# Kernel optimization log

Measured on AMD Instinct MI355X. Metric: run time of the kernel, lower is better.

## Reference

```python
"""Hybrid decoder trunk: DEPTH residual layers over a causal token sequence.

Even layers: one combined input projection feeding two parallel head groups,
  (A) differential attention (4 heads, two softmax maps per head, learned lambda,
      T5 relative-position bias shared by all layers) and
  (B) causal multi-scale pooling (4 channel groups, trailing windows 2/4/8/16,
      cumulative-sum mean minus the token, per-group linear map, per-channel scale);
  outputs concatenated into one output projection.
Odd layers: short gated convolution y = W_out(B * conv3(C * h)).
Every layer: mixer sub-layer, cross-attention into 256 memory tokens (4 heads),
squared-ReLU MLP; pre-RMSNorm before each sub-layer, plain residual adds,
one final RMSNorm.

Inputs: x (BATCH, SEQ, D_MODEL), mem (BATCH, 256, D_MODEL), weights.
Output: (BATCH, SEQ, D_MODEL).
"""
import math
import jax, jax.numpy as jnp
from jax import lax

D_MODEL = 1024
BATCH = 16
SEQ = 4096
DEPTH = 4

N_MEM = 256
A_HEADS = 4
A_QK_DIM = 64
A_V_DIM = 2 * A_QK_DIM
A_QK_COLS = A_HEADS * 2 * A_QK_DIM
A_WIDTH = A_HEADS * A_V_DIM
POOL_WINDOWS = (2, 4, 8, 16)
POOL_GROUPS = len(POOL_WINDOWS)
POOL_GROUP_DIM = (D_MODEL // 2) // POOL_GROUPS
POOL_WIDTH = POOL_GROUPS * POOL_GROUP_DIM
EVEN_IN = 2 * A_QK_COLS + A_WIDTH + POOL_WIDTH
EVEN_MIX = A_WIDTH + POOL_WIDTH
CONV_WIDTH = 3
CONV_DIM = D_MODEL
X_HEADS = 4
X_HEAD_DIM = D_MODEL // X_HEADS
D_FF = 4 * D_MODEL
REL_BUCKETS = 32
REL_MAX_EXACT = REL_BUCKETS // 2
REL_MAX_DIST = 128
Q_BLOCK = 128
N_EVEN = (DEPTH + 1) // 2
N_ODD = DEPTH // 2
EPS = 1e-6


def rms_norm(x, g):
    xf = x.astype(jnp.float32)
    y = xf * lax.rsqrt(jnp.mean(xf * xf, axis=-1, keepdims=True) + EPS)
    return (y * g.astype(jnp.float32)).astype(x.dtype)


def t5_bucket(n):
    small = n < REL_MAX_EXACT
    nf = jnp.maximum(n, 1).astype(jnp.float32)
    large = REL_MAX_EXACT + (jnp.log(nf / REL_MAX_EXACT)
                             / math.log(REL_MAX_DIST / REL_MAX_EXACT)
                             * (REL_BUCKETS - REL_MAX_EXACT)).astype(jnp.int32)
    large = jnp.minimum(large, REL_BUCKETS - 1)
    return jnp.where(small, n, large)


def diff_attention(q1, q2, k1, k2, v, lam, bias_dist):
    B, S = q1.shape[0], q1.shape[1]
    nb = S // Q_BLOCK
    scale = A_QK_DIM ** -0.5
    qb1 = q1.reshape(B, nb, Q_BLOCK, A_HEADS, A_QK_DIM).transpose(1, 0, 2, 3, 4)
    qb2 = q2.reshape(B, nb, Q_BLOCK, A_HEADS, A_QK_DIM).transpose(1, 0, 2, 3, 4)
    starts = jnp.arange(nb, dtype=jnp.int32) * Q_BLOCK
    kpos = jnp.arange(S, dtype=jnp.int32)

    def block(args):
        qa, qc, start = args
        qpos = start + jnp.arange(Q_BLOCK, dtype=jnp.int32)
        dist = qpos[:, None] - kpos[None, :]
        causal = dist >= 0
        bias = bias_dist[:, jnp.clip(dist, 0, S - 1)]

        def probs(q, k):
            s = jnp.einsum('bqhd,bkhd->bhqk', q, k).astype(jnp.float32) * scale + bias
            s = jnp.where(causal, s, -jnp.inf)
            return jax.nn.softmax(s, axis=-1)

        a = probs(qa, k1) - lam * probs(qc, k2)
        return jnp.einsum('bhqk,bkhd->bqhd', a.astype(v.dtype), v)

    out = lax.map(block, (qb1, qb2, starts))
    return out.transpose(1, 0, 2, 3, 4).reshape(B, S, A_HEADS, A_V_DIM)


def multi_scale_pool(u, pool_w, pool_scale):
    B, S = u.shape[0], u.shape[1]
    ug = u.reshape(B, S, POOL_GROUPS, POOL_GROUP_DIM).astype(jnp.float32)
    c = jnp.concatenate([jnp.zeros((B, 1, POOL_GROUPS, POOL_GROUP_DIM), jnp.float32),
                         jnp.cumsum(ug, axis=1)], axis=1)
    t = jnp.arange(S, dtype=jnp.int32)
    pooled = []
    for gi, w in enumerate(POOL_WINDOWS):
        cg = c[:, :, gi]
        cp = jnp.concatenate([jnp.zeros((B, w - 1, POOL_GROUP_DIM), jnp.float32), cg], axis=1)
        win_sum = cg[:, 1:] - cp[:, :S]
        count = jnp.minimum(t + 1, w).astype(jnp.float32)[None, :, None]
        pooled.append(win_sum / count - ug[:, :, gi])
    p = jnp.stack(pooled, axis=2).astype(u.dtype)
    y = jnp.einsum('bsgc,gcd->bsgd', p, pool_w) * pool_scale.reshape(POOL_GROUPS, POOL_GROUP_DIM)
    return y.reshape(B, S, POOL_WIDTH)


def even_mixer(h, w_in, w_out, lq1, lk1, lq2, lk2, subln_g, pool_w, pool_scale,
               bias_dist, lambda_init):
    B, S = h.shape[0], h.shape[1]
    proj = h @ w_in
    q = proj[..., :A_QK_COLS].reshape(B, S, A_HEADS, 2, A_QK_DIM)
    k = proj[..., A_QK_COLS:2 * A_QK_COLS].reshape(B, S, A_HEADS, 2, A_QK_DIM)
    v = proj[..., 2 * A_QK_COLS:2 * A_QK_COLS + A_WIDTH].reshape(B, S, A_HEADS, A_V_DIM)
    u = proj[..., 2 * A_QK_COLS + A_WIDTH:]
    lam = (jnp.exp(jnp.sum(lq1.astype(jnp.float32) * lk1.astype(jnp.float32)))
           - jnp.exp(jnp.sum(lq2.astype(jnp.float32) * lk2.astype(jnp.float32)))
           + lambda_init)
    o = diff_attention(q[..., 0, :], q[..., 1, :], k[..., 0, :], k[..., 1, :], v, lam, bias_dist)
    o = (rms_norm(o, subln_g) * (1.0 - lambda_init)).reshape(B, S, A_WIDTH)
    y = multi_scale_pool(u, pool_w, pool_scale)
    return jnp.concatenate([o, y], axis=-1) @ w_out


def odd_mixer(h, w_in, conv_w, w_out):
    S = h.shape[1]
    proj = h @ w_in
    b_gate = proj[..., :CONV_DIM]
    c_gate = proj[..., CONV_DIM:2 * CONV_DIM]
    z = c_gate * proj[..., 2 * CONV_DIM:]
    zp = jnp.pad(z, ((0, 0), (CONV_WIDTH - 1, 0), (0, 0)))
    y = zp[:, 0:S] * conv_w[0]
    for tap in range(1, CONV_WIDTH):
        y = y + zp[:, tap:tap + S] * conv_w[tap]
    return (b_gate * y) @ w_out


def cross_attention(h, mem_n, wq, wkv, wo):
    B, S = h.shape[0], h.shape[1]
    M = mem_n.shape[1]
    q = (h @ wq).reshape(B, S, X_HEADS, X_HEAD_DIM)
    kv = (mem_n @ wkv).reshape(B, M, 2, X_HEADS, X_HEAD_DIM)
    s = jnp.einsum('bshd,bmhd->bhsm', q, kv[:, :, 0]).astype(jnp.float32) * X_HEAD_DIM ** -0.5
    p = jax.nn.softmax(s, axis=-1)
    o = jnp.einsum('bhsm,bmhd->bshd', p.astype(h.dtype), kv[:, :, 1]).reshape(B, S, D_MODEL)
    return o @ wo


def sq_relu_mlp(h, w1, w2):
    a = jax.nn.relu(h @ w1)
    return (a * a) @ w2


def setup_inputs(seed: int = 0) -> dict:
    key = jax.random.key(seed)
    ks = iter(jax.random.split(key, 32))
    f32 = jnp.float32

    def nrm(shape, scale):
        return jax.random.normal(next(ks), shape, f32) * scale

    def gain(shape):
        return 1.0 + nrm(shape, 0.02)

    return {
        "x": nrm((BATCH, SEQ, D_MODEL), 1.0),
        "mem": nrm((BATCH, N_MEM, D_MODEL), 1.0),
        "rel_bias": nrm((REL_BUCKETS, A_HEADS), 0.5),
        "mem_norm_g": gain((D_MODEL,)),
        "norm_mix_g": gain((DEPTH, D_MODEL)),
        "norm_xattn_g": gain((DEPTH, D_MODEL)),
        "norm_mlp_g": gain((DEPTH, D_MODEL)),
        "final_norm_g": gain((D_MODEL,)),
        "ab_w_in": nrm((N_EVEN, D_MODEL, EVEN_IN), D_MODEL ** -0.5),
        "ab_w_out": nrm((N_EVEN, EVEN_MIX, D_MODEL), EVEN_MIX ** -0.5),
        "lambda_q1": nrm((N_EVEN, A_QK_DIM), 0.1),
        "lambda_k1": nrm((N_EVEN, A_QK_DIM), 0.1),
        "lambda_q2": nrm((N_EVEN, A_QK_DIM), 0.1),
        "lambda_k2": nrm((N_EVEN, A_QK_DIM), 0.1),
        "subln_g": gain((N_EVEN, A_V_DIM)),
        "pool_w": nrm((N_EVEN, POOL_GROUPS, POOL_GROUP_DIM, POOL_GROUP_DIM), POOL_GROUP_DIM ** -0.5),
        "pool_scale": 1.0 + nrm((N_EVEN, POOL_WIDTH), 0.1),
        "conv_w_in": nrm((N_ODD, D_MODEL, 3 * CONV_DIM), D_MODEL ** -0.5),
        "conv_w": nrm((N_ODD, CONV_WIDTH, CONV_DIM), CONV_WIDTH ** -0.5),
        "conv_w_out": nrm((N_ODD, CONV_DIM, D_MODEL), CONV_DIM ** -0.5),
        "xattn_wq": nrm((DEPTH, D_MODEL, D_MODEL), D_MODEL ** -0.5),
        "xattn_wkv": nrm((DEPTH, D_MODEL, 2 * D_MODEL), D_MODEL ** -0.5),
        "xattn_wo": nrm((DEPTH, D_MODEL, D_MODEL), D_MODEL ** -0.5),
        "mlp_w1": nrm((DEPTH, D_MODEL, D_FF), D_MODEL ** -0.5),
        "mlp_w2": nrm((DEPTH, D_FF, D_MODEL), D_FF ** -0.5),
    }


def reference(x, mem, rel_bias, mem_norm_g, norm_mix_g, norm_xattn_g, norm_mlp_g,
              final_norm_g, ab_w_in, ab_w_out, lambda_q1, lambda_k1, lambda_q2,
              lambda_k2, subln_g, pool_w, pool_scale, conv_w_in, conv_w, conv_w_out,
              xattn_wq, xattn_wkv, xattn_wo, mlp_w1, mlp_w2):
    S = x.shape[1]
    buckets = t5_bucket(jnp.arange(S, dtype=jnp.int32))
    bias_dist = rel_bias.astype(jnp.float32)[buckets].T
    mem_n = rms_norm(mem, mem_norm_g)
    h = x
    for l in range(DEPTH):
        i = l // 2
        hn = rms_norm(h, norm_mix_g[l])
        if l % 2 == 0:
            lambda_init = 0.8 - 0.6 * math.exp(-0.3 * l)
            h = h + even_mixer(hn, ab_w_in[i], ab_w_out[i], lambda_q1[i], lambda_k1[i],
                               lambda_q2[i], lambda_k2[i], subln_g[i], pool_w[i],
                               pool_scale[i], bias_dist, lambda_init)
        else:
            h = h + odd_mixer(hn, conv_w_in[i], conv_w[i], conv_w_out[i])
        h = h + cross_attention(rms_norm(h, norm_xattn_g[l]), mem_n,
                                xattn_wq[l], xattn_wkv[l], xattn_wo[l])
        h = h + sq_relu_mlp(rms_norm(h, norm_mlp_g[l]), mlp_w1[l], mlp_w2[l])
    return rms_norm(h, final_norm_g)
```

## Files before the change

### kernel.hip

```cpp
#include <hip/hip_runtime.h>
#include <hip/hip_cooperative_groups.h>
#include <hip/hip_bf16.h>
#include <cstdio>
#include <cstdint>
#include <cmath>
namespace cg = cooperative_groups;
namespace pg8 {
#define PG8_LAS __attribute__((address_space(3)))
typedef unsigned short bf16_t;
typedef short bf16x8 __attribute__((ext_vector_type(8)));
typedef float f32x4 __attribute__((ext_vector_type(4)));
typedef unsigned u32x4 __attribute__((ext_vector_type(4)));
constexpr int BM = 256, BK = 64, HALF = 128, HTB = HALF * BK * 2  , STAGE_BYTES = 8 * HTB, NXCD = 8, WGM = 8;

__host__ __device__ __forceinline__ int lds_byte(int r, int c) { const int st = (r >> 4) * 2 + (c >> 5), rr = r & 15, cc = c & 31, ob = rr * 64 + cc * 2; return st * 1024 + (ob ^ (((ob >> 9) & 1) << 5)); }
__host__ __device__ __forceinline__ void stage_rc(int b, int& R, int& C) { const int st = b / 1024, sb = b % 1024, swz = sb ^ (((sb >> 9) & 1) << 5); R = (st >> 1) * 16 + swz / 64; C = (st & 1) * 32 + (swz % 64) / 2; }
__host__ __device__ __forceinline__ int perm32(int rho) { const int n = rho >> 4, i = rho & 15; return 8 * (i >> 2) + 4 * n + (i & 3); }

struct Unit { int pm, pn; };
struct Gemm { const bf16_t* A; const bf16_t* Bt; int M, N, K; };

struct StaticOrder {
    int nM, nN, nwg, G, c;
    __host__ __device__ void init(int M, int N, int G_, int c_) { nM = M / BM; nN = N / BM; nwg = nM * nN; G = G_; c = c_; }
    __host__ __device__ bool next(int i, Unit& u) const {
        const long L = (long)i * G + c; if (L >= nwg) return false;
        int wgid = (int)L; { const int q = nwg / NXCD, r = nwg % NXCD, xcd = wgid % NXCD, off = wgid / NXCD; wgid = (xcd < r ? xcd * (q + 1) : r * (q + 1) + (xcd - r) * q) + off; }
        const int nig = WGM * nN, gid = wgid / nig, fm = gid * WGM, gsz = (nM - fm) < WGM ? (nM - fm) : WGM;
        u.pm = fm + ((wgid % nig) % gsz); u.pn = (wgid % nig) / gsz; return true;
    }
    __device__ __forceinline__ void a_ready(const Unit&) const {}
    __device__ __forceinline__ void done(const Unit&) const {}
};

__device__ __forceinline__ unsigned cvt_pk_bf16(float lo, float hi) { unsigned r; asm volatile("v_cvt_pk_bf16_f32 %0, %1, %2" : "=v"(r) : "v"(lo), "v"(hi)); return r; }
typedef float f32x2 __attribute__((ext_vector_type(2)));
__device__ __forceinline__ float row_rstd(const float* ssq, int row) {
    const f32x4* p = (const f32x4*)(ssq + (size_t)row * 16);
    const f32x4 a = p[0], b = p[1], c = p[2], d = p[3];
    const float s = (((a[0] + a[1]) + (a[2] + a[3])) + ((b[0] + b[1]) + (b[2] + b[3]))) + (((c[0] + c[1]) + (c[2] + c[3])) + ((d[0] + d[1]) + (d[2] + d[3])));
    return __builtin_amdgcn_rsqf(s * (1.0f / 1024.0f) + 1e-6f);
}
template <int ACT  , bool SCALE> struct EpiProj {
    static constexpr bool PERM = true, AFTER_DRAIN = false;
    bf16_t* O; int ldc; const float* ssq; const PG8_LAS float* rsl; int pm0;
    __device__ __forceinline__ void operator()(const f32x4 (&acc)[2][2][4][2], const Unit& u, int wr, int wc, int fr, int fq) const {
        const int row0 = u.pm * BM + wr * 64 + fr, col0 = u.pn * BM + wc * 32 + 8 * fq;
#pragma unroll
        for (int ai = 0; ai < 2; ++ai)
#pragma unroll
            for (int m = 0; m < 4; ++m) { const int row = row0 + ai * HALF + m * 16; bf16_t* rowp = O + (size_t)row * ldc + col0;
                float sc = 1.f; if (SCALE) sc = rsl ? rsl[((u.pm - pm0) >> 3) * 256 + (row & 255)] : row_rstd(ssq, row);
#pragma unroll
                for (int bj = 0; bj < 2; ++bj) { f32x4 v0 = acc[ai][bj][m][0] * sc, v1 = acc[ai][bj][m][1] * sc;
                    if (ACT == 1) {
#pragma unroll
                        for (int j = 0; j < 4; ++j) { const float a = __builtin_fmaxf(v0[j], 0.f), b = __builtin_fmaxf(v1[j], 0.f); v0[j] = a * a; v1[j] = b * b; } }
                    u32x4 w; w.x = cvt_pk_bf16(v0[0], v0[1]); w.y = cvt_pk_bf16(v0[2], v0[3]); w.z = cvt_pk_bf16(v1[0], v1[1]); w.w = cvt_pk_bf16(v1[2], v1[3]);
                    __builtin_nontemporal_store(w, (u32x4*)(rowp + bj * HALF)); } }
    }
};
struct EpiResid {
    static constexpr bool PERM = true, AFTER_DRAIN = false;
    bf16_t* hb; float* ssq;
    __device__ __forceinline__ void operator()(const f32x4 (&acc)[2][2][4][2], const Unit& u, int wr, int wc, int fr, int fq) const {
        const int row0 = u.pm * BM + wr * 64 + fr, col0 = u.pn * BM + wc * 32 + 8 * fq;
        u32x4 hv[2][4][2];
#pragma unroll
        for (int ai = 0; ai < 2; ++ai)
#pragma unroll
            for (int m = 0; m < 4; ++m)
#pragma unroll
                for (int bj = 0; bj < 2; ++bj) hv[ai][m][bj] = *(const u32x4*)(hb + (size_t)(row0 + ai * HALF + m * 16) * 1024 + col0 + bj * HALF);
#pragma unroll
        for (int ai = 0; ai < 2; ++ai)
#pragma unroll
            for (int m = 0; m < 4; ++m) { const int row = row0 + ai * HALF + m * 16; float s = 0.f;
#pragma unroll
                for (int bj = 0; bj < 2; ++bj) { const size_t off = (size_t)row * 1024 + col0 + bj * HALF;
                    const u32x4 h4 = hv[ai][m][bj];
                    const f32x4 b0 = {__uint_as_float(h4.x << 16), __uint_as_float(h4.x & 0xffff0000u), __uint_as_float(h4.y << 16), __uint_as_float(h4.y & 0xffff0000u)};
                    const f32x4 b1 = {__uint_as_float(h4.z << 16), __uint_as_float(h4.z & 0xffff0000u), __uint_as_float(h4.w << 16), __uint_as_float(h4.w & 0xffff0000u)};
                    const f32x4 v0 = acc[ai][bj][m][0] + b0, v1 = acc[ai][bj][m][1] + b1;
                    u32x4 w; w.x = cvt_pk_bf16(v0[0], v0[1]); w.y = cvt_pk_bf16(v0[2], v0[3]); w.z = cvt_pk_bf16(v1[0], v1[1]); w.w = cvt_pk_bf16(v1[2], v1[3]);
                    *(u32x4*)(hb + off) = w;
                    s += ((v0[0] * v0[0] + v0[1] * v0[1]) + (v0[2] * v0[2] + v0[3] * v0[3])) + ((v1[0] * v1[0] + v1[1] * v1[1]) + (v1[2] * v1[2] + v1[3] * v1[3])); }
                s += __shfl_xor(s, 16); s += __shfl_xor(s, 32);
                if (fq == 0) ssq[(size_t)row * 16 + u.pn * 4 + wc] = s; }
    }
};
template <class Epi, class Sched, bool ALIGN_EPI = false, bool SP2 = false>
__device__ __forceinline__ void gemm_phase(PG8_LAS unsigned char* lds, const Gemm g, const Sched& S, const Epi& E) {
    int tid_ = threadIdx.x; asm volatile("" : "+v"(tid_));
    const int tid = tid_, wid = __builtin_amdgcn_readfirstlane(tid >> 6), lane = tid & 63, wr = wid >> 2, wc = wid & 3, fr = lane & 15, fq = lane >> 4;
    const int K = g.K, nt = K / BK;
    unsigned voffA[2], voffB[2];
#pragma unroll
    for (int i = 0; i < 2; ++i) { int R, C; stage_rc(tid * 16 + i * 8192, R, C); const int Rb = Epi::PERM ? ((R & ~31) + perm32(R & 31)) : R;
        voffA[i] = (unsigned)(R * K + C) * 2u; voffB[i] = (unsigned)(Rb * K + C) * 2u; }
    const size_t kstep = (size_t)(BK * 2);
// ... 529 lines not shown
    __syncthreads();
    if (threadIdx.x == 0) {
        unsigned* bar = b.bar;
        __builtin_amdgcn_s_waitcnt(0);
        unsigned nloc = b.st[0], nx = b.st[1];
        if (nloc == 0u) { xcd_barrier_complete(bar, b.x, nloc, nx); b.st[0] = nloc; b.st[1] = nx; }
        const unsigned old = xb_add(&bar[XB_XSUB(b.x)], 1u);
        const unsigned gen = old / nloc;
        if (old + 1u == (gen + 1u) * nloc) {
            __builtin_amdgcn_fence(__ATOMIC_RELEASE, "agent");
            asm volatile("s_waitcnt vmcnt(0)" ::: "memory");
            const unsigned og = xb_add(&bar[XB_TOP], 1u);
            const unsigned tg = og / nx;
            if (og + 1u == (tg + 1u) * nx) xb_add(&bar[XB_TOPGEN], 1u);
            else XB_SPIN(xb_ld(&bar[XB_TOPGEN]) == tg, bar);
            __builtin_amdgcn_fence(__ATOMIC_ACQUIRE, "agent");
            xb_add(&bar[XB_XGEN(b.x)], 1u);
            asm volatile("s_waitcnt vmcnt(0)" ::: "memory");
        } else {
            XB_SPIN(xb_ld(&bar[XB_XGEN(b.x)]) == gen, bar);
            __builtin_amdgcn_fence(__ATOMIC_ACQUIRE, "agent");
            asm volatile("s_waitcnt vmcnt(0)" ::: "memory");
        }
    }
    __syncthreads();
}

constexpr int XB_ST_OFF = LDS_BYTES - 64;
__global__ void __launch_bounds__(NWAVES * 64, 2) trunk_fwd(Args args) {
    extern __shared__ __attribute__((aligned(16))) unsigned char lds[];
    cg::grid_group grid = cg::this_grid();
    LAS unsigned char* L = (LAS unsigned char*)lds;
    if (threadIdx.x == 0) { ((volatile LAS unsigned*)(L + XB_ST_OFF))[0] = 0u; ((volatile LAS unsigned*)(L + XB_ST_OFF))[1] = 0u; }
    __syncthreads();
    if (blockIdx.x == 0) for (int i = threadIdx.x; i < XCD_BAR_WORDS; i += NWAVES * 64) ((unsigned*)args.ws)[i] = 0u;
    const int ph_hi = args.hi; int ph0 = args.lo;
    if (ph0 == 0) {
        const int l = 0, li = 0; (void)l; (void)li;
        int tid_ = threadIdx.x, G_ = gridDim.x, bid_ = blockIdx.x; asm volatile("" : "+v"(tid_), "+s"(G_), "+s"(bid_));
        const int tid = tid_, lane = tid & 63, wid = __builtin_amdgcn_readfirstlane(tid >> 6), G = G_, bid = bid_, gw = bid * NWAVES + wid, NGW = G * NWAVES;
        const __attribute__((address_space(4))) Args* ap = (const __attribute__((address_space(4))) Args*)__builtin_amdgcn_kernarg_segment_ptr();
        asm volatile("" : "+s"(ap));
#define ARGIN(i) (ap->in[i])
        unsigned char* ws = ap->ws;
        float* out = ap->out;
        float* TAB = (float*)(ws + WS_SMALL); float* LAM = (float*)(ws + WS_SMALL + 16384);
        bf16* WIN = (bf16*)(ws + WS_WIN); bf16* WOUT = (bf16*)(ws + WS_WOUT); bf16* CIN = (bf16*)(ws + WS_CIN); bf16* COUT = (bf16*)(ws + WS_COUT);
        bf16* WQ = (bf16*)(ws + WS_WQ); bf16* WK = (bf16*)(ws + WS_WK); bf16* WV = (bf16*)(ws + WS_WV); bf16* WO = (bf16*)(ws + WS_WO); bf16* W1 = (bf16*)(ws + WS_W1); bf16* W2 = (bf16*)(ws + WS_W2);
        bf16* MEMN = (bf16*)(ws + WS_MEMN); bf16* KB = (bf16*)(ws + WS_KB); bf16* VT = (bf16*)(ws + WS_VT); float* SSQ = (float*)(ws + WS_SSQ);
        bf16* HB = (bf16*)(ws + WS_HB); bf16* MIX = (bf16*)(ws + WS_MIX); bf16* BIG = (bf16*)(ws + WS_BIG); bf16* ORAW = (bf16*)(ws + WS_ORAW);
#ifndef DIS_PRO
            LAS float* scr = (LAS float*)(L + wid * 16384);
            constexpr int NIT = 15616;
            struct TD { const float* W; const float* rs; bf16* WT; int ldn, Nc, ldk, ncs, item; float cs; };
#define TDESC(R, D) do { int r = (R); D.rs = nullptr; D.ldk = 1024; D.ncs = 0; D.cs = 1.f; \
                if (r < 1024) { const int i = r >> 9; D.W = ARGIN(I_ABWIN) + (size_t)i * 1024 * 2048; D.ldn = 2048; D.Nc = 2048; D.WT = WIN + (size_t)i * 2048 * 1024; D.rs = ARGIN(I_NMIXG) + (2 * i) * 1024; D.ncs = 512; D.cs = C2A; D.item = r & 511; } \
                else if ((r -= 1024) < 256) { const int i = r >> 7; D.W = ARGIN(I_ABWOUT) + (size_t)i * 1024 * 1024; D.ldn = 1024; D.Nc = 1024; D.WT = WOUT + (size_t)i * 1024 * 1024; D.item = r & 127; } \
                else if ((r -= 256) < 1536) { const int i = r / 768; D.W = ARGIN(I_CWIN) + (size_t)i * 1024 * 3072; D.ldn = 3072; D.Nc = 3072; D.WT = CIN + (size_t)i * 3072 * 1024; D.rs = ARGIN(I_NMIXG) + (2 * i + 1) * 1024; D.item = r % 768; } \
                else if ((r -= 1536) < 512) { const int i = r >> 8; D.W = ARGIN(I_CWOUT) + (size_t)i * 1024 * 1024; D.ldn = 1024; D.Nc = 1024; D.WT = COUT + (size_t)i * 1024 * 1024; D.item = r & 255; } \
                else if ((r -= 512) < 1024) { const int i = r >> 8; D.W = ARGIN(I_WQ) + (size_t)i * 1024 * 1024; D.ldn = 1024; D.Nc = 1024; D.WT = WQ + (size_t)i * 1024 * 1024; D.rs = ARGIN(I_NXG) + i * 1024; D.ncs = 1024; D.cs = C2X; D.item = r & 255; } \
                else if ((r -= 1024) < 1024) { const int i = r >> 8; D.W = ARGIN(I_WKV) + (size_t)i * 1024 * 2048; D.ldn = 2048; D.Nc = 1024; D.WT = WK + (size_t)i * 1024 * 1024; D.item = r & 255; } \
                else if ((r -= 1024) < 1024) { const int i = r >> 8; D.W = ARGIN(I_WKV) + (size_t)i * 1024 * 2048 + 1024; D.ldn = 2048; D.Nc = 1024; D.WT = WV + (size_t)i * 1024 * 1024; D.item = r & 255; } \
                else if ((r -= 1024) < 1024) { const int i = r >> 8; D.W = ARGIN(I_WO) + (size_t)i * 1024 * 1024; D.ldn = 1024; D.Nc = 1024; D.WT = WO + (size_t)i * 1024 * 1024; D.item = r & 255; } \
                else if ((r -= 1024) < 4096) { const int i = r >> 10; D.W = ARGIN(I_W1) + (size_t)i * 1024 * 4096; D.ldn = 4096; D.Nc = 4096; D.WT = W1 + (size_t)i * 4096 * 1024; D.rs = ARGIN(I_NMLPG) + i * 1024; D.item = r & 1023; } \
                else { r -= 4096; const int i = r >> 10; D.W = ARGIN(I_W2) + (size_t)i * 4096 * 1024; D.ldn = 1024; D.Nc = 1024; D.WT = W2 + (size_t)i * 1024 * 4096; D.ldk = 4096; D.item = r & 1023; } } while (0)
#define TLOAD(D, V) do { const int nblk_ = D.Nc / 64, kb_ = D.item / nblk_, nb_ = D.item % nblk_; const float* wp_ = D.W + (size_t)(64 * kb_ + (lane >> 4)) * D.ldn + 64 * nb_ + (lane & 15) * 4; \
                _Pragma("unroll") for (int i = 0; i < 16; ++i) V[i] = *(const f32x4*)(wp_ + (size_t)(4 * i) * D.ldn); } while (0)
            { f32x4 tv[16]; TD d, dn; int it = gw; bool have = it < NIT;
              LAS float* scr2 = (LAS float*)(L + wid * 16640);
              if (have) { TDESC(it, d); TLOAD(d, tv); }
              while (have) {
                const int itn = it + NGW; const bool hn = itn < NIT;
                const int nblk = d.Nc / 64, kb = d.item / nblk, nb = d.item % nblk, k0 = 64 * kb, n0 = 64 * nb;
                const int n4 = (lane & 15) * 4, kq = lane >> 4;
                const float csl = (n0 + n4 < d.ncs) ? d.cs : 1.f;
#pragma unroll
                for (int i = 0; i < 16; ++i) { const int kk = 4 * i + kq; float sc = csl; if (d.rs) sc *= d.rs[k0 + kk];
                    scr2[(n4 + 0) * 65 + kk] = tv[i][0] * sc; scr2[(n4 + 1) * 65 + kk] = tv[i][1] * sc; scr2[(n4 + 2) * 65 + kk] = tv[i][2] * sc; scr2[(n4 + 3) * 65 + kk] = tv[i][3] * sc; }
                if (hn) { TDESC(itn, dn); TLOAD(dn, tv); }
                asm volatile("s_waitcnt lgkmcnt(0)" ::: "memory");
                const int c = lane & 7;
#pragma unroll
                for (int j = 0; j < 8; ++j) { const int n = (lane >> 3) + 8 * j; const LAS float* sp = scr2 + n * 65 + 8 * c;
                    v4u o; o.x = pk2(sp[0], sp[1]); o.y = pk2(sp[2], sp[3]); o.z = pk2(sp[4], sp[5]); o.w = pk2(sp[6], sp[7]);
                    *(v4u*)(d.WT + (size_t)(n0 + n) * d.ldk + k0 + 8 * c) = o; }
                asm volatile("s_waitcnt lgkmcnt(0)" ::: "memory");
                d = dn; it = itn; have = hn;
              } }
#undef TDESC
#undef TLOAD
            for (int t = gw; t < 2 * 4 * 16 * 16; t += NGW) {
                const int nb = t & 15, c8 = (t >> 4) & 15, g = (t >> 8) & 3, i = t >> 10, n = nb * 64 + lane;
                const float* pw = ARGIN(I_POOLW) + ((size_t)(i * 4 + g) * 128 + c8 * 8) * 128; const float* psc = ARGIN(I_POOLS) + i * 512 + g * 128;
                const float* wo = ARGIN(I_ABWOUT) + (size_t)i * 1024 * 1024 + (size_t)(512 + g * 128) * 1024 + n;
                float a[8];
#pragma unroll
                for (int e = 0; e < 8; ++e) a[e] = 0.f;
#pragma unroll 8
                for (int d = 0; d < 128; ++d) { const float w = wo[(size_t)d * 1024] * psc[d];
#pragma unroll
                    for (int e = 0; e < 8; ++e) a[e] += pw[e * 128 + d] * w; }
                v4u o; o.x = pk2(a[0], a[1]); o.y = pk2(a[2], a[3]); o.z = pk2(a[4], a[5]); o.w = pk2(a[6], a[7]);
                *(v4u*)(WOUT + (size_t)i * 1024 * 1024 + (size_t)n * 1024 + 512 + g * 128 + c8 * 8) = o;
            }
            for (int row = gw; row < 16 * NMEM; row += NGW) {
                const f32x4* xr = (const f32x4*)(ARGIN(I_MEM) + (size_t)row * DM) + lane; const f32x4* gr = (const f32x4*)(ARGIN(I_MEMG)) + lane;
                f32x4 v[4]; float s = 0.f;
#pragma unroll
                for (int j = 0; j < 4; ++j) { v[j] = xr[64 * j]; s += (v[j][0] * v[j][0] + v[j][1] * v[j][1]) + (v[j][2] * v[j][2] + v[j][3] * v[j][3]); }
                const float rstd = __builtin_amdgcn_rsqf(wave_sum(s) * (1.f / DM) + EPS);
                v2u* o8 = (v2u*)(MEMN + (size_t)row * DM) + lane;
#pragma unroll
                for (int j = 0; j < 4; ++j) { const f32x4 g4 = gr[64 * j]; v2u w; w.x = pk2(v[j][0] * rstd * g4[0], v[j][1] * rstd * g4[1]); w.y = pk2(v[j][2] * rstd * g4[2], v[j][3] * rstd * g4[3]); o8[64 * j] = w; }
            }
            for (int row = gw; row < M; row += 2 * NGW) {
                const int row1 = row + NGW;
                const f32x4* xr0 = (const f32x4*)(ARGIN(I_X) + (size_t)row * DM) + lane; const f32x4* xr1 = (const f32x4*)(ARGIN(I_X) + (size_t)row1 * DM) + lane;
                f32x4 v0[4], v1[4];
#pragma unroll
                for (int j = 0; j < 4; ++j) { v0[j] = xr0[64 * j]; v1[j] = xr1[64 * j]; }
                v2u* o80 = (v2u*)(HB + (size_t)row * DM) + lane; v2u* o81 = (v2u*)(HB + (size_t)row1 * DM) + lane;
                float s0 = 0.f, s1 = 0.f;
#pragma unroll
                for (int j = 0; j < 4; ++j) { s0 += (v0[j][0] * v0[j][0] + v0[j][1] * v0[j][1]) + (v0[j][2] * v0[j][2] + v0[j][3] * v0[j][3]); s1 += (v1[j][0] * v1[j][0] + v1[j][1] * v1[j][1]) + (v1[j][2] * v1[j][2] + v1[j][3] * v1[j][3]);
                    v2u w; w.x = pk2(v0[j][0], v0[j][1]); w.y = pk2(v0[j][2], v0[j][3]); o80[64 * j] = w; w.x = pk2(v1[j][0], v1[j][1]); w.y = pk2(v1[j][2], v1[j][3]); o81[64 * j] = w; }
                s0 = wave_sum(s0); s1 = wave_sum(s1);
                if (lane < 16) { SSQ[(size_t)row * 16 + lane] = (lane == 0) ? s0 : 0.f; SSQ[(size_t)row1 * 16 + lane] = (lane == 0) ? s1 : 0.f; }
            }
            for (int e = bid * 512 + tid; e < 4 * TABN; e += G * 512) {
                const int h = e / TABN, d = e % TABN - 256; float v;
                if (d < 0) v = -INFINITY;
                else { int bk; if (d < 16) bk = d; else { bk = 16 + (int)(__builtin_amdgcn_logf((float)d * 0.0625f) * (16.0f / 3.0f)); bk = bk < 31 ? bk : 31; }
                       v = (ARGIN(I_RELB)[bk * 4 + h] - ARGIN(I_RELB)[31 * 4 + h]) * LOG2E; }
                TAB[e] = v;
            }
            if (bid == 0 && tid < 2) {
                float a = 0.f, b = 0.f;
                for (int d = 0; d < 64; ++d) { a += ARGIN(I_LQ1)[tid * 64 + d] * ARGIN(I_LK1)[tid * 64 + d]; b += ARGIN(I_LQ2)[tid * 64 + d] * ARGIN(I_LK2)[tid * 64 + d]; }
                LAM[tid] = __builtin_amdgcn_exp2f(a * LOG2E) - __builtin_amdgcn_exp2f(b * LOG2E) + (tid == 0 ? LAMBDA_INIT0 : LAMBDA_INIT2);
            }
#endif
        ph0 = 1; if (ph0 < ph_hi) grid.sync();
#undef ARGIN
    }
    (void)xcd_barrier_post((unsigned*)args.ws, (volatile LAS unsigned*)(L + XB_ST_OFF));
    for (int ph = ph0; ph < ph_hi; ++ph) {
        int kind, l; decode_phase(ph, kind, l); const int li = l >> 1;
        int tid_ = threadIdx.x, G_ = gridDim.x, bid_ = blockIdx.x; asm volatile("" : "+v"(tid_), "+s"(G_), "+s"(bid_));
        const int tid = tid_, lane = tid & 63, wid = __builtin_amdgcn_readfirstlane(tid >> 6), G = G_, bid = bid_, gw = bid * NWAVES + wid, NGW = G * NWAVES;
        const __attribute__((address_space(4))) Args* ap = (const __attribute__((address_space(4))) Args*)__builtin_amdgcn_kernarg_segment_ptr();
        asm volatile("" : "+s"(ap));
#define ARGIN(i) (ap->in[i])
        unsigned char* ws = ap->ws;
        float* out = ap->out;
        float* TAB = (float*)(ws + WS_SMALL); float* LAM = (float*)(ws + WS_SMALL + 16384);
        bf16* WIN = (bf16*)(ws + WS_WIN); bf16* WOUT = (bf16*)(ws + WS_WOUT); bf16* CIN = (bf16*)(ws + WS_CIN); bf16* COUT = (bf16*)(ws + WS_COUT);
        bf16* WQ = (bf16*)(ws + WS_WQ); bf16* WK = (bf16*)(ws + WS_WK); bf16* WV = (bf16*)(ws + WS_WV); bf16* WO = (bf16*)(ws + WS_WO); bf16* W1 = (bf16*)(ws + WS_W1); bf16* W2 = (bf16*)(ws + WS_W2);
        bf16* MEMN = (bf16*)(ws + WS_MEMN); bf16* KB = (bf16*)(ws + WS_KB); bf16* VT = (bf16*)(ws + WS_VT); float* SSQ = (float*)(ws + WS_SSQ);
        bf16* HB = (bf16*)(ws + WS_HB); bf16* MIX = (bf16*)(ws + WS_MIX); bf16* BIG = (bf16*)(ws + WS_BIG); bf16* ORAW = (bf16*)(ws + WS_ORAW);
        if (kind == K_MIXPROJ || kind == K_XQ) {
            if (kind == K_MIXPROJ && l == 0) {
                for (int z = 0; z < 2; ++z) {
                    pg8::Gemm g{z == 0 ? MEMN : WV, z == 0 ? WK : MEMN, 4096, 4096, 1024}; pg8::StaticOrder S; S.init(4096, 4096, G, bid);
                    pg8::EpiProj<0, false> E{z == 0 ? KB : VT, 4096, nullptr, nullptr, 0};
#ifndef DIS_G0
                    pg8::gemm_phase<pg8::EpiProj<0, false>, pg8::StaticOrder, true, true>(L, g, S, E);
#endif
                }
            }
            const bf16* Bt; int N;
            if (kind == K_XQ) { Bt = WQ + (size_t)l * 1024 * 1024; N = 1024; }
            else if ((l & 1) == 0) { Bt = WIN + (size_t)li * 2048 * 1024; N = 2048; }
            else { Bt = CIN + (size_t)li * 3072 * 1024; N = 3072; }
            pg8::Gemm g{HB, Bt, M, N, 1024}; pg8::StaticOrder S; S.init(M, N, G, bid);
#define PG8_LAS __attribute__((address_space(3)))
            const PG8_LAS float* rsl = nullptr; int pm0 = 0;
            if (G == 256) {
                PG8_LAS float* rw = (PG8_LAS float*)(L + 131072); pg8::Unit u0, uu; S.next(0, u0); pm0 = u0.pm; int last = -1;
                for (int i = 0; S.next(i, uu); ++i) { const int slot = (uu.pm - pm0) >> 3; if (slot != last && slot >= 0 && slot < 8) { if (tid < 256) rw[slot * 256 + tid] = pg8::row_rstd(SSQ, uu.pm * 256 + tid); last = slot; } }
                asm volatile("s_waitcnt vmcnt(0) lgkmcnt(0)" ::: "memory"); __syncthreads(); rsl = rw;
            }
            pg8::EpiProj<0, true> E{BIG, N, SSQ, rsl, pm0};
#ifndef DIS_G1
            pg8::gemm_phase<pg8::EpiProj<0, true>, pg8::StaticOrder, true, true>(L, g, S, E);
#endif
            if (kind == K_XQ) {
                asm volatile("s_waitcnt vmcnt(0)" ::: "memory"); __syncthreads();
                pg8::Unit xu;
                for (int i = 0; S.next(i, xu); ++i) { const int tm = xu.pm, h = xu.pn, b = tm >> 4;
#ifndef DIS_XAT
                    xat::unit(L, BIG + (size_t)tm * 256 * 1024 + h * 256, KB + (size_t)b * 256 * 4096 + l * 1024 + h * 256, VT + (size_t)(l * 1024 + h * 256) * 4096 + b * 256, MIX + (size_t)tm * 256 * 1024 + h * 256);
#endif
                }
            }
        }
        else if (kind == K_UP) {
            pg8::Gemm g{HB, W1 + (size_t)l * 4096 * 1024, M, 4096, 1024}; pg8::StaticOrder S; S.init(M, 4096, G, bid);
            const PG8_LAS float* rsl = nullptr; int pm0 = 0;
            if (G == 256) {
                PG8_LAS float* rw = (PG8_LAS float*)(L + 131072); pg8::Unit u0, uu; S.next(0, u0); pm0 = u0.pm; int last = -1;
                for (int i = 0; S.next(i, uu); ++i) { const int slot = (uu.pm - pm0) >> 3; if (slot != last && slot >= 0 && slot < 8) { if (tid < 256) rw[slot * 256 + tid] = pg8::row_rstd(SSQ, uu.pm * 256 + tid); last = slot; } }
                asm volatile("s_waitcnt vmcnt(0) lgkmcnt(0)" ::: "memory"); __syncthreads(); rsl = rw;
            }
            pg8::EpiProj<1, true> E{BIG, 4096, SSQ, rsl, pm0};
#ifndef DIS_G2
            pg8::gemm_phase<pg8::EpiProj<1, true>, pg8::StaticOrder, true, true>(L, g, S, E);
#endif
        }
        else if (kind == K_MIXOUT || kind == K_XO || kind == K_DOWN) {
            const bf16* A; const bf16* Bt; int K = 1024;
            if (kind == K_MIXOUT) { A = MIX; Bt = ((l & 1) == 0 ? WOUT : COUT) + (size_t)li * 1024 * 1024; }
            else if (kind == K_XO) { A = MIX; Bt = WO + (size_t)l * 1024 * 1024; }
            else { A = BIG; Bt = W2 + (size_t)l * 1024 * 4096; K = 4096; }
            pg8::Gemm g{A, Bt, M, 1024, K}; pg8::StaticOrder S; S.init(M, 1024, G, bid);
            pg8::EpiResid E{HB, SSQ};
#ifndef DIS_G3
            pg8::gemm_phase<pg8::EpiResid, pg8::StaticOrder, true, true>(L, g, S, E);
#endif
        }
        else if (kind == K_ATTN) {
            const LAS float* tab = (const LAS float*)(L + TAB_OFF); int cur_h = -1;
            for (int item = bid; item < 256; item += G) {
                const int it2 = (item & 7) * 32 + (item >> 3), b = it2 >> 4, h = (it2 >> 2) & 3, sq = it2 & 3;
                if (h != cur_h) { __syncthreads(); { LAS float* tw = (LAS float*)(L + TAB_OFF); const float t0v = TAB[h * TABN + tid]; const float t1v = TAB[h * TABN + (tid < TABN - 512 ? tid + 512 : tid)]; tw[tid] = t0v; if (tid < TABN - 512) tw[tid + 512] = t1v; } cur_h = h; asm volatile("s_waitcnt vmcnt(0) lgkmcnt(0)" ::: "memory"); __syncthreads(); }
                for (int qi = 0; qi < 4; ++qi) {
                    const int qb = qi == 0 ? 15 - sq : qi == 1 ? 8 + sq : qi == 2 ? 7 - sq : sq;
                    for (int vh = 0; vh < 4; ++vh) { const int mp = vh >> 1, j = vh & 1;
#ifndef DIS_ATTN
                        attn_body::attn_unit<8>(b, qb, (const attn_body::bf16*)(BIG + h * 128 + mp * 64), (const attn_body::bf16*)(BIG + 512 + h * 128 + mp * 64), (const attn_body::bf16*)(BIG + 1024 + h * 128 + j * 64),
                                                (attn_body::bf16*)(ORAW + mp * 512 + h * 128 + j * 64), tab, (char*)lds);
#endif
                        asm volatile("s_waitcnt vmcnt(0)" ::: "memory");
                    }
                    __syncthreads();
                    { int lane_ = threadIdx.x & 63; asm volatile("" : "+v"(lane_));
                      const float lam = LAM[li], post = 1.0f - (li == 0 ? LAMBDA_INIT0 : LAMBDA_INIT2);
                      const f32x4* gp = (const f32x4*)(ARGIN(I_SUBLN) + li * 128 + (lane_ & 15) * 8); const f32x4 ga = gp[0], gb = gp[1];
                      const size_t rowbase = (size_t)b * SEQ + (size_t)qb * 256 + wid * 32 + (lane_ >> 4); const int cofs = h * 128 + (lane_ & 15) * 8;
                      v4u aa[8], cc[8];
#pragma unroll
                      for (int it = 0; it < 8; ++it) { const size_t row = rowbase + it * 4; aa[it] = *(const v4u*)(ORAW + row * 1024 + cofs); cc[it] = *(const v4u*)(ORAW + row * 1024 + 512 + cofs); }
#pragma unroll
                      for (int it = 0; it < 8; ++it) { const size_t row = rowbase + it * 4; const v4u a = aa[it], c = cc[it];
                        float v[8] = {bf_lo(a.x) - lam * bf_lo(c.x), bf_hi(a.x) - lam * bf_hi(c.x), bf_lo(a.y) - lam * bf_lo(c.y), bf_hi(a.y) - lam * bf_hi(c.y),
                                      bf_lo(a.z) - lam * bf_lo(c.z), bf_hi(a.z) - lam * bf_hi(c.z), bf_lo(a.w) - lam * bf_lo(c.w), bf_hi(a.w) - lam * bf_hi(c.w)};
                        float sv = 0.f;
#pragma unroll
                        for (int e = 0; e < 8; ++e) sv += v[e] * v[e];
                        sv += __shfl_xor(sv, 1); sv += __shfl_xor(sv, 2); sv += __shfl_xor(sv, 4); sv += __shfl_xor(sv, 8);
                        const float r = __builtin_amdgcn_rsqf(sv * (1.0f / 128.0f) + EPS) * post;
                        v4u o; o.x = pk2(v[0] * r * ga[0], v[1] * r * ga[1]); o.y = pk2(v[2] * r * ga[2], v[3] * r * ga[3]); o.z = pk2(v[4] * r * gb[0], v[5] * r * gb[1]); o.w = pk2(v[6] * r * gb[2], v[7] * r * gb[3]);
                        *(v4u*)(MIX + row * 1024 + cofs) = o; }
                    }
                }
            }
#ifndef DIS_POOL
            { const int w = 2 << (lane >> 4);
              for (int task = gw; task < M / 32; task += NGW) {
                const int row0 = task * 32, t0 = row0 & (SEQ - 1);
                const bf16* up = BIG + (size_t)row0 * 2048 + 1536 + lane * 8; bf16* op = MIX + (size_t)row0 * 1024 + 512 + lane * 8;
                float sum[8];
#pragma unroll
                for (int e = 0; e < 8; ++e) sum[e] = 0.f;
                if (t0 > 0) for (int jj = 1; jj <= w; ++jj) {   const v4u q = *(const v4u*)(up - (size_t)jj * 2048);
                    sum[0] += bf_lo(q.x); sum[1] += bf_hi(q.x); sum[2] += bf_lo(q.y); sum[3] += bf_hi(q.y); sum[4] += bf_lo(q.z); sum[5] += bf_hi(q.z); sum[6] += bf_lo(q.w); sum[7] += bf_hi(q.w); }
                for (int i0 = 0; i0 < 32; i0 += 4) {
                    v4u qq[4], oo[4];
#pragma unroll
                    for (int k = 0; k < 4; ++k) { qq[k] = *(const v4u*)(up + (size_t)(i0 + k) * 2048); oo[k] = *(const v4u*)(up + ((long)(i0 + k) - w) * 2048); }
#pragma unroll
                    for (int k = 0; k < 4; ++k) { const int i = i0 + k; const v4u q = qq[k], o = oo[k];
                    float cur[8] = {bf_lo(q.x), bf_hi(q.x), bf_lo(q.y), bf_hi(q.y), bf_lo(q.z), bf_hi(q.z), bf_lo(q.w), bf_hi(q.w)};
#pragma unroll
                    for (int e = 0; e < 8; ++e) sum[e] += cur[e];
                    const int t = t0 + i;
                    if (t - w >= 0) {
                        sum[0] -= bf_lo(o.x); sum[1] -= bf_hi(o.x); sum[2] -= bf_lo(o.y); sum[3] -= bf_hi(o.y); sum[4] -= bf_lo(o.z); sum[5] -= bf_hi(o.z); sum[6] -= bf_lo(o.w); sum[7] -= bf_hi(o.w); }
                    const float rc = 1.0f / (float)((t + 1) < w ? (t + 1) : w);
                    v4u r; r.x = pk2(sum[0] * rc - cur[0], sum[1] * rc - cur[1]); r.y = pk2(sum[2] * rc - cur[2], sum[3] * rc - cur[3]); r.z = pk2(sum[4] * rc - cur[4], sum[5] * rc - cur[5]); r.w = pk2(sum[6] * rc - cur[6], sum[7] * rc - cur[7]);
                    *(v4u*)(op + (size_t)i * 1024) = r; }
                }
              } }
#endif
        }
        else if (kind == K_CONV) {
#ifndef DIS_CONV
            for (int task = gw; task < (M / 32) * 2; task += NGW) {
                const int row0 = (task >> 1) * 32, t0 = row0 & (SEQ - 1), ch = (task & 1) * 512 + lane * 8;
                const float* cw = ARGIN(I_CW) + (size_t)li * 3 * 1024 + ch;
                float w0[8], w1[8], w2[8];
#pragma unroll
                for (int e = 0; e < 8; ++e) { w0[e] = cw[e]; w1[e] = cw[1024 + e]; w2[e] = cw[2048 + e]; }
                const bf16* pp = BIG + (size_t)row0 * 3072 + ch; bf16* op = MIX + (size_t)row0 * 1024 + ch;
                float z1[8], z2[8];
#pragma unroll
                for (int e = 0; e < 8; ++e) { z1[e] = 0.f; z2[e] = 0.f; }
                if (t0 > 0) {
                    const v4u c1 = *(const v4u*)(pp - 3072 + 1024), x1 = *(const v4u*)(pp - 3072 + 2048), c2 = *(const v4u*)(pp - 2 * 3072 + 1024), x2 = *(const v4u*)(pp - 2 * 3072 + 2048);
                    z1[0] = bf_lo(c1.x) * bf_lo(x1.x); z1[1] = bf_hi(c1.x) * bf_hi(x1.x); z1[2] = bf_lo(c1.y) * bf_lo(x1.y); z1[3] = bf_hi(c1.y) * bf_hi(x1.y);
                    z1[4] = bf_lo(c1.z) * bf_lo(x1.z); z1[5] = bf_hi(c1.z) * bf_hi(x1.z); z1[6] = bf_lo(c1.w) * bf_lo(x1.w); z1[7] = bf_hi(c1.w) * bf_hi(x1.w);
                    z2[0] = bf_lo(c2.x) * bf_lo(x2.x); z2[1] = bf_hi(c2.x) * bf_hi(x2.x); z2[2] = bf_lo(c2.y) * bf_lo(x2.y); z2[3] = bf_hi(c2.y) * bf_hi(x2.y);
                    z2[4] = bf_lo(c2.z) * bf_lo(x2.z); z2[5] = bf_hi(c2.z) * bf_hi(x2.z); z2[6] = bf_lo(c2.w) * bf_lo(x2.w); z2[7] = bf_hi(c2.w) * bf_hi(x2.w);
                }
                for (int i0 = 0; i0 < 32; i0 += 4) {
                    v4u bqq[4], cqq[4], xqq[4];
#pragma unroll
                    for (int k = 0; k < 4; ++k) { bqq[k] = *(const v4u*)(pp + (size_t)(i0 + k) * 3072); cqq[k] = *(const v4u*)(pp + (size_t)(i0 + k) * 3072 + 1024); xqq[k] = *(const v4u*)(pp + (size_t)(i0 + k) * 3072 + 2048); }
#pragma unroll
                    for (int k = 0; k < 4; ++k) { const int i = i0 + k; const v4u bq = bqq[k], cq = cqq[k], xq = xqq[k];
                    const float bb[8] = {bf_lo(bq.x), bf_hi(bq.x), bf_lo(bq.y), bf_hi(bq.y), bf_lo(bq.z), bf_hi(bq.z), bf_lo(bq.w), bf_hi(bq.w)};
                    const float z[8] = {bf_lo(cq.x) * bf_lo(xq.x), bf_hi(cq.x) * bf_hi(xq.x), bf_lo(cq.y) * bf_lo(xq.y), bf_hi(cq.y) * bf_hi(xq.y), bf_lo(cq.z) * bf_lo(xq.z), bf_hi(cq.z) * bf_hi(xq.z), bf_lo(cq.w) * bf_lo(xq.w), bf_hi(cq.w) * bf_hi(xq.w)};
                    float y[8];
#pragma unroll
                    for (int e = 0; e < 8; ++e) { y[e] = bb[e] * (z2[e] * w0[e] + z1[e] * w1[e] + z[e] * w2[e]); z2[e] = z1[e]; z1[e] = z[e]; }
                    v4u r; r.x = pk2(y[0], y[1]); r.y = pk2(y[2], y[3]); r.z = pk2(y[4], y[5]); r.w = pk2(y[6], y[7]);
                    *(v4u*)(op + (size_t)i * 1024) = r; }
                }
            }
#endif
        }
        else {
            const f32x4* gr = (const f32x4*)(ARGIN(I_FING) + lane * 8);
            const f32x4 g0 = gr[0], g1 = gr[1], g2 = gr[128], g3 = gr[129];
            for (int row0 = gw; row0 < M; row0 += 2 * NGW) {
                v4u h0[2], h1[2];
#pragma unroll
                for (int k = 0; k < 2; ++k) { const bf16* hp = HB + (size_t)(row0 + k * NGW) * DM + lane * 8; h0[k] = *(const v4u*)(hp); h1[k] = *(const v4u*)(hp + 512); }
#pragma unroll
                for (int k = 0; k < 2; ++k) { float* op = out + (size_t)(row0 + k * NGW) * DM + lane * 8;
                    const f32x4 a0 = {bf_lo(h0[k].x), bf_hi(h0[k].x), bf_lo(h0[k].y), bf_hi(h0[k].y)}, a1 = {bf_lo(h0[k].z), bf_hi(h0[k].z), bf_lo(h0[k].w), bf_hi(h0[k].w)};
                    const f32x4 a2 = {bf_lo(h1[k].x), bf_hi(h1[k].x), bf_lo(h1[k].y), bf_hi(h1[k].y)}, a3 = {bf_lo(h1[k].z), bf_hi(h1[k].z), bf_lo(h1[k].w), bf_hi(h1[k].w)};
                    float sq = ((a0[0] * a0[0] + a0[1] * a0[1]) + (a0[2] * a0[2] + a0[3] * a0[3])) + ((a1[0] * a1[0] + a1[1] * a1[1]) + (a1[2] * a1[2] + a1[3] * a1[3]))
                             + ((a2[0] * a2[0] + a2[1] * a2[1]) + (a2[2] * a2[2] + a2[3] * a2[3])) + ((a3[0] * a3[0] + a3[1] * a3[1]) + (a3[2] * a3[2] + a3[3] * a3[3]));
                    const float r = __builtin_amdgcn_rsqf(wave_sum(sq) * (1.f / DM) + EPS);
                    *(f32x4*)(op) = a0 * r * g0; *(f32x4*)(op + 4) = a1 * r * g1; *(f32x4*)(op + 512) = a2 * r * g2; *(f32x4*)(op + 516) = a3 * r * g3; }
            }
        }
        if (ph + 1 < ph_hi) { XcdBarrier xb_; xb_.bar = (unsigned*)ws; xb_.x = xb_xcc_id(); xb_.st = (volatile LAS unsigned*)(L + XB_ST_OFF); xcd_barrier(xb_); }
    }
}


#ifndef N_LAUNCH_MODE
#define N_LAUNCH_MODE 1
#endif
extern "C" void kernel_launch(void* const* d_in, const int* in_sizes, int n_in, void* d_out, int out_size, void* d_ws, size_t ws_size, hipStream_t stream) {
    static int grid = 0;
    if (grid == 0) {
        if (n_in != 25 || in_sizes[0] != M * DM || out_size != M * DM || ws_size < WS_END) { fprintf(stderr, "kernel_launch: unexpected shapes (n_in %d, in0 %d, out %d, ws %zu); nothing launched\n", n_in, n_in > 0 ? in_sizes[0] : -1, out_size, ws_size); grid = -1; return; }
        int dev = 0, cus = 0, per_cu = 0;
        hipGetDevice(&dev); hipDeviceGetAttribute(&cus, hipDeviceAttributeMultiprocessorCount, dev);
        if (hipFuncSetAttribute((const void*)trunk_fwd, hipFuncAttributeMaxDynamicSharedMemorySize, LDS_BYTES) != hipSuccess) { fprintf(stderr, "kernel_launch: hipFuncSetAttribute failed\n"); grid = -1; return; }
        if (hipOccupancyMaxActiveBlocksPerMultiprocessor(&per_cu, (const void*)trunk_fwd, NWAVES * 64, LDS_BYTES) != hipSuccess || per_cu < 1) { fprintf(stderr, "kernel_launch: occupancy query gave %d\n", per_cu); per_cu = 1; }
        (void)hipGetLastError();
        grid = cus;
    }
    if (grid < 0) return;
    Args a{};
    for (int i = 0; i < 25; ++i) a.in[i] = (const float*)d_in[i];
    a.out = (float*)d_out; a.ws = (unsigned char*)d_ws;
#if N_LAUNCH_MODE == 1
    a.lo = 0; a.hi = NPHASE;
    { void* kargs[] = {&a}; hipError_t e = hipLaunchCooperativeKernel((const void*)trunk_fwd, dim3(grid), dim3(NWAVES * 64), kargs, LDS_BYTES, stream);
      if (e != hipSuccess) fprintf(stderr, "cooperative launch failed: %s (grid %d)\n", hipGetErrorString(e), grid); }
// ... 7 lines not shown
```

Measured before the change: 9.637 ms.

## Fuse C*h gating product into odd-layer input projection epilogue

The odd-layer conv input projection weights are transposed with the C and h column blocks interleaved in 128-column halves, so each 256-wide GEMM tile holds matching C and h columns. The GEMM epilogue multiplies them and writes only the product, which shrinks the intermediate buffer from 3072 to 2048 columns. The conv kernel then reads the precomputed gate instead of two separate streams. This cuts global-memory writes and reads of the intermediate, but the product is now rounded to bf16 once rather than formed in fp32 from two bf16 values.

```diff
diff --git a/kernel.hip b/kernel.hip
--- a/kernel.hip
+++ b/kernel.hip
@@ -43,9 +43,21 @@
 }
 template <int ACT  , bool SCALE> struct EpiProj {
     static constexpr bool PERM = true, AFTER_DRAIN = false;
+    int zfrom, zcol;
     bf16_t* O; int ldc; const float* ssq; const PG8_LAS float* rsl; int pm0;
     __device__ __forceinline__ void operator()(const f32x4 (&acc)[2][2][4][2], const Unit& u, int wr, int wc, int fr, int fq) const {
         const int row0 = u.pm * BM + wr * 64 + fr, col0 = u.pn * BM + wc * 32 + 8 * fq;
+        if constexpr (ACT == 0 && SCALE) { if (u.pn >= zfrom) {
+            const int zc = zcol + (u.pn - zfrom) * HALF + wc * 32 + 8 * fq;
+#pragma unroll
+            for (int ai = 0; ai < 2; ++ai)
+#pragma unroll
+                for (int m = 0; m < 4; ++m) { const int row = row0 + ai * HALF + m * 16;
+                    const float sc = rsl ? rsl[((u.pm - pm0) >> 3) * 256 + (row & 255)] : row_rstd(ssq, row);
+                    const f32x4 z0 = (acc[ai][0][m][0] * sc) * (acc[ai][1][m][0] * sc), z1 = (acc[ai][0][m][1] * sc) * (acc[ai][1][m][1] * sc);
+                    u32x4 w; w.x = cvt_pk_bf16(z0[0], z0[1]); w.y = cvt_pk_bf16(z0[2], z0[3]); w.z = cvt_pk_bf16(z1[0], z1[1]); w.w = cvt_pk_bf16(z1[2], z1[3]);
+                    __builtin_nontemporal_store(w, (u32x4*)(O + (size_t)row * ldc + zc)); }
+            return; } }
 #pragma unroll
         for (int ai = 0; ai < 2; ++ai)
 #pragma unroll
@@ -681,11 +693,11 @@
 #ifndef DIS_PRO
             LAS float* scr = (LAS float*)(L + wid * 16384);
             constexpr int NIT = 15616;
-            struct TD { const float* W; const float* rs; bf16* WT; int ldn, Nc, ldk, ncs, item; float cs; };
-#define TDESC(R, D) do { int r = (R); D.rs = nullptr; D.ldk = 1024; D.ncs = 0; D.cs = 1.f; \
+            struct TD { const float* W; const float* rs; bf16* WT; int ldn, Nc, ldk, ncs, item, remap; float cs; };
+#define TDESC(R, D) do { int r = (R); D.rs = nullptr; D.ldk = 1024; D.ncs = 0; D.cs = 1.f; D.remap = 0; \
                 if (r < 1024) { const int i = r >> 9; D.W = ARGIN(I_ABWIN) + (size_t)i * 1024 * 2048; D.ldn = 2048; D.Nc = 2048; D.WT = WIN + (size_t)i * 2048 * 1024; D.rs = ARGIN(I_NMIXG) + (2 * i) * 1024; D.ncs = 512; D.cs = C2A; D.item = r & 511; } \
                 else if ((r -= 1024) < 256) { const int i = r >> 7; D.W = ARGIN(I_ABWOUT) + (size_t)i * 1024 * 1024; D.ldn = 1024; D.Nc = 1024; D.WT = WOUT + (size_t)i * 1024 * 1024; D.item = r & 127; } \
-                else if ((r -= 256) < 1536) { const int i = r / 768; D.W = ARGIN(I_CWIN) + (size_t)i * 1024 * 3072; D.ldn = 3072; D.Nc = 3072; D.WT = CIN + (size_t)i * 3072 * 1024; D.rs = ARGIN(I_NMIXG) + (2 * i + 1) * 1024; D.item = r % 768; } \
+                else if ((r -= 256) < 1536) { const int i = r / 768; D.W = ARGIN(I_CWIN) + (size_t)i * 1024 * 3072; D.ldn = 3072; D.Nc = 3072; D.WT = CIN + (size_t)i * 3072 * 1024; D.rs = ARGIN(I_NMIXG) + (2 * i + 1) * 1024; D.item = r % 768; D.remap = 1; } \
                 else if ((r -= 1536) < 512) { const int i = r >> 8; D.W = ARGIN(I_CWOUT) + (size_t)i * 1024 * 1024; D.ldn = 1024; D.Nc = 1024; D.WT = COUT + (size_t)i * 1024 * 1024; D.item = r & 255; } \
                 else if ((r -= 512) < 1024) { const int i = r >> 8; D.W = ARGIN(I_WQ) + (size_t)i * 1024 * 1024; D.ldn = 1024; D.Nc = 1024; D.WT = WQ + (size_t)i * 1024 * 1024; D.rs = ARGIN(I_NXG) + i * 1024; D.ncs = 1024; D.cs = C2X; D.item = r & 255; } \
                 else if ((r -= 1024) < 1024) { const int i = r >> 8; D.W = ARGIN(I_WKV) + (size_t)i * 1024 * 2048; D.ldn = 2048; D.Nc = 1024; D.WT = WK + (size_t)i * 1024 * 1024; D.item = r & 255; } \
@@ -702,6 +714,7 @@
                 const int itn = it + NGW; const bool hn = itn < NIT;
                 const int nblk = d.Nc / 64, kb = d.item / nblk, nb = d.item % nblk, k0 = 64 * kb, n0 = 64 * nb;
                 const int n4 = (lane & 15) * 4, kq = lane >> 4;
+                const int on0 = !d.remap || n0 < 1024 ? n0 : (n0 < 2048 ? 1024 + ((n0 - 1024) >> 7) * 256 + ((n0 - 1024) & 127) : 1024 + ((n0 - 2048) >> 7) * 256 + 128 + ((n0 - 2048) & 127));
                 const float csl = (n0 + n4 < d.ncs) ? d.cs : 1.f;
 #pragma unroll
                 for (int i = 0; i < 16; ++i) { const int kk = 4 * i + kq; float sc = csl; if (d.rs) sc *= d.rs[k0 + kk];
@@ -712,7 +725,7 @@
 #pragma unroll
                 for (int j = 0; j < 8; ++j) { const int n = (lane >> 3) + 8 * j; const LAS float* sp = scr2 + n * 65 + 8 * c;
                     v4u o; o.x = pk2(sp[0], sp[1]); o.y = pk2(sp[2], sp[3]); o.z = pk2(sp[4], sp[5]); o.w = pk2(sp[6], sp[7]);
-                    *(v4u*)(d.WT + (size_t)(n0 + n) * d.ldk + k0 + 8 * c) = o; }
+                    *(v4u*)(d.WT + (size_t)(on0 + n) * d.ldk + k0 + 8 * c) = o; }
                 asm volatile("s_waitcnt lgkmcnt(0)" ::: "memory");
                 d = dn; it = itn; have = hn;
               } }
@@ -791,7 +804,7 @@
             if (kind == K_MIXPROJ && l == 0) {
                 for (int z = 0; z < 2; ++z) {
                     pg8::Gemm g{z == 0 ? MEMN : WV, z == 0 ? WK : MEMN, 4096, 4096, 1024}; pg8::StaticOrder S; S.init(4096, 4096, G, bid);
-                    pg8::EpiProj<0, false> E{z == 0 ? KB : VT, 4096, nullptr, nullptr, 0};
+                    pg8::EpiProj<0, false> E{0x7fffffff, 0, z == 0 ? KB : VT, 4096, nullptr, nullptr, 0};
 #ifndef DIS_G0
                     pg8::gemm_phase<pg8::EpiProj<0, false>, pg8::StaticOrder, true, true>(L, g, S, E);
 #endif
@@ -809,7 +822,7 @@
                 for (int i = 0; S.next(i, uu); ++i) { const int slot = (uu.pm - pm0) >> 3; if (slot != last && slot >= 0 && slot < 8) { if (tid < 256) rw[slot * 256 + tid] = pg8::row_rstd(SSQ, uu.pm * 256 + tid); last = slot; } }
                 asm volatile("s_waitcnt vmcnt(0) lgkmcnt(0)" ::: "memory"); __syncthreads(); rsl = rw;
             }
-            pg8::EpiProj<0, true> E{BIG, N, SSQ, rsl, pm0};
+            pg8::EpiProj<0, true> E{N == 3072 ? 4 : 0x7fffffff, 1024, BIG, N == 3072 ? 2048 : N, SSQ, rsl, pm0};
 #ifndef DIS_G1
             pg8::gemm_phase<pg8::EpiProj<0, true>, pg8::StaticOrder, true, true>(L, g, S, E);
 #endif
@@ -831,7 +844,7 @@
                 for (int i = 0; S.next(i, uu); ++i) { const int slot = (uu.pm - pm0) >> 3; if (slot != last && slot >= 0 && slot < 8) { if (tid < 256) rw[slot * 256 + tid] = pg8::row_rstd(SSQ, uu.pm * 256 + tid); last = slot; } }
                 asm volatile("s_waitcnt vmcnt(0) lgkmcnt(0)" ::: "memory"); __syncthreads(); rsl = rw;
             }
-            pg8::EpiProj<1, true> E{BIG, 4096, SSQ, rsl, pm0};
+            pg8::EpiProj<1, true> E{0x7fffffff, 0, BIG, 4096, SSQ, rsl, pm0};
 #ifndef DIS_G2
             pg8::gemm_phase<pg8::EpiProj<1, true>, pg8::StaticOrder, true, true>(L, g, S, E);
 #endif
@@ -920,25 +933,23 @@
                 float w0[8], w1[8], w2[8];
 #pragma unroll
                 for (int e = 0; e < 8; ++e) { w0[e] = cw[e]; w1[e] = cw[1024 + e]; w2[e] = cw[2048 + e]; }
-                const bf16* pp = BIG + (size_t)row0 * 3072 + ch; bf16* op = MIX + (size_t)row0 * 1024 + ch;
+                const bf16* pp = BIG + (size_t)row0 * 2048 + ch; bf16* op = MIX + (size_t)row0 * 1024 + ch;
                 float z1[8], z2[8];
 #pragma unroll
                 for (int e = 0; e < 8; ++e) { z1[e] = 0.f; z2[e] = 0.f; }
                 if (t0 > 0) {
-                    const v4u c1 = *(const v4u*)(pp - 3072 + 1024), x1 = *(const v4u*)(pp - 3072 + 2048), c2 = *(const v4u*)(pp - 2 * 3072 + 1024), x2 = *(const v4u*)(pp - 2 * 3072 + 2048);
-                    z1[0] = bf_lo(c1.x) * bf_lo(x1.x); z1[1] = bf_hi(c1.x) * bf_hi(x1.x); z1[2] = bf_lo(c1.y) * bf_lo(x1.y); z1[3] = bf_hi(c1.y) * bf_hi(x1.y);
-                    z1[4] = bf_lo(c1.z) * bf_lo(x1.z); z1[5] = bf_hi(c1.z) * bf_hi(x1.z); z1[6] = bf_lo(c1.w) * bf_lo(x1.w); z1[7] = bf_hi(c1.w) * bf_hi(x1.w);
-                    z2[0] = bf_lo(c2.x) * bf_lo(x2.x); z2[1] = bf_hi(c2.x) * bf_hi(x2.x); z2[2] = bf_lo(c2.y) * bf_lo(x2.y); z2[3] = bf_hi(c2.y) * bf_hi(x2.y);
-                    z2[4] = bf_lo(c2.z) * bf_lo(x2.z); z2[5] = bf_hi(c2.z) * bf_hi(x2.z); z2[6] = bf_lo(c2.w) * bf_lo(x2.w); z2[7] = bf_hi(c2.w) * bf_hi(x2.w);
+                    const v4u q1 = *(const v4u*)(pp - 2048 + 1024), q2 = *(const v4u*)(pp - 2 * 2048 + 1024);
+                    z1[0] = bf_lo(q1.x); z1[1] = bf_hi(q1.x); z1[2] = bf_lo(q1.y); z1[3] = bf_hi(q1.y); z1[4] = bf_lo(q1.z); z1[5] = bf_hi(q1.z); z1[6] = bf_lo(q1.w); z1[7] = bf_hi(q1.w);
+                    z2[0] = bf_lo(q2.x); z2[1] = bf_hi(q2.x); z2[2] = bf_lo(q2.y); z2[3] = bf_hi(q2.y); z2[4] = bf_lo(q2.z); z2[5] = bf_hi(q2.z); z2[6] = bf_lo(q2.w); z2[7] = bf_hi(q2.w);
                 }
                 for (int i0 = 0; i0 < 32; i0 += 4) {
-                    v4u bqq[4], cqq[4], xqq[4];
-#pragma unroll
-                    for (int k = 0; k < 4; ++k) { bqq[k] = *(const v4u*)(pp + (size_t)(i0 + k) * 3072); cqq[k] = *(const v4u*)(pp + (size_t)(i0 + k) * 3072 + 1024); xqq[k] = *(const v4u*)(pp + (size_t)(i0 + k) * 3072 + 2048); }
-#pragma unroll
-                    for (int k = 0; k < 4; ++k) { const int i = i0 + k; const v4u bq = bqq[k], cq = cqq[k], xq = xqq[k];
+                    v4u bqq[4], zqq[4];
+#pragma unroll
+                    for (int k = 0; k < 4; ++k) { bqq[k] = *(const v4u*)(pp + (size_t)(i0 + k) * 2048); zqq[k] = *(const v4u*)(pp + (size_t)(i0 + k) * 2048 + 1024); }
+#pragma unroll
+                    for (int k = 0; k < 4; ++k) { const int i = i0 + k; const v4u bq = bqq[k], zq = zqq[k];
                     const float bb[8] = {bf_lo(bq.x), bf_hi(bq.x), bf_lo(bq.y), bf_hi(bq.y), bf_lo(bq.z), bf_hi(bq.z), bf_lo(bq.w), bf_hi(bq.w)};
-                    const float z[8] = {bf_lo(cq.x) * bf_lo(xq.x), bf_hi(cq.x) * bf_hi(xq.x), bf_lo(cq.y) * bf_lo(xq.y), bf_hi(cq.y) * bf_hi(xq.y), bf_lo(cq.z) * bf_lo(xq.z), bf_hi(cq.z) * bf_hi(xq.z), bf_lo(cq.w) * bf_lo(xq.w), bf_hi(cq.w) * bf_hi(xq.w)};
+                    const float z[8] = {bf_lo(zq.x), bf_hi(zq.x), bf_lo(zq.y), bf_hi(zq.y), bf_lo(zq.z), bf_hi(zq.z), bf_lo(zq.w), bf_hi(zq.w)};
                     float y[8];
 #pragma unroll
                     for (int e = 0; e < 8; ++e) { y[e] = bb[e] * (z2[e] * w0[e] + z1[e] * w1[e] + z[e] * w2[e]); z2[e] = z1[e]; z1[e] = z[e]; }
```

Result: no change. 9.585 ms (-0.5%).
